# Optimization experiments

Hardware: AMD Instinct MI355X
Metric: run time of the kernel (lower is better)

Reference implementation:

```python
import jax, jax.numpy as jnp
from jax import lax


D_MODEL = 1024
BATCH = 8
SEQ = 4096
DEPTH = 2

CTX_LEN = 256
GRID_W = 64
N_BRANCH = 4
BR_W = D_MODEL // N_BRANCH
HEAD_DIM = 64
HEADS = BR_W // HEAD_DIM
N_PARTS = 12
P_IN = N_PARTS * BR_W
CHUNK = 64
GLA_LR = 16
GLA_NORMALIZER = 16.0
RWKV_DECAY_LR = 64
RWKV_A_LR = 64
RWKV_G_LR = 160
D_FF = 2816
ROPE_BASE = 10000.0
EPS = 1e-6


def _rmsnorm(x, g):
    xf = x.astype(jnp.float32)
    y = xf * lax.rsqrt(jnp.mean(xf * xf, axis=-1, keepdims=True) + EPS)
    return y.astype(x.dtype) * g


def _head_norm(o, g, center):
    of = o.astype(jnp.float32)
    if center:
        of = of - jnp.mean(of, axis=-1, keepdims=True)
    of = of * lax.rsqrt(jnp.mean(of * of, axis=-1, keepdims=True) + EPS)
    B, T, H, d = o.shape
    return of.reshape(B, T, H * d) * g


def _heads(x):
    B, T, _ = x.shape
    return x.reshape(B, T, HEADS, HEAD_DIM).transpose(0, 2, 1, 3)


def _unheads(x):
    return x.transpose(0, 2, 1, 3)


def _to_chunks(x):
    B, H, T, d = x.shape
    return x.reshape(B, H, T // CHUNK, CHUNK, d).transpose(2, 0, 1, 3, 4)


def _from_chunks(x):
    N, B, H, C, d = x.shape
    return x.transpose(1, 2, 0, 3, 4).reshape(B, H, N * C, d)


def _neighbours(x):
    xp = jnp.pad(x, ((0, 0), (1, 1), (0, 0)))
    return xp[:, :-2], xp[:, 2:]


def _dwconv3(x, w):
    prev, nxt = _neighbours(x)
    return prev * w[0] + x * w[1] + nxt * w[2]


def _axial_rope(T):
    rows = T // GRID_W
    row = jnp.repeat(jnp.arange(rows, dtype=jnp.float32), GRID_W)
    col = jnp.tile(jnp.arange(GRID_W, dtype=jnp.float32), rows)
    n_freq = HEAD_DIM // 4
    inv = ROPE_BASE ** (-jnp.arange(n_freq, dtype=jnp.float32) / n_freq)
    ang = jnp.concatenate([row[:, None] * inv, col[:, None] * inv], axis=-1)
    return jnp.cos(ang), jnp.sin(ang)


def _rope(x, cos, sin):
    half = x.shape[-1] // 2
    x1, x2 = x[..., :half], x[..., half:]
    return jnp.concatenate([x1 * cos - x2 * sin, x1 * sin + x2 * cos], axis=-1)


def _gla_scan(q, k, v, log_a, s0, reverse):
    if s0 is None:
        s0 = jnp.zeros(q.shape[:2] + (q.shape[-1], v.shape[-1]), jnp.float32)
    if reverse:
        q, k, v, log_a = (jnp.flip(t, axis=2) for t in (q, k, v, log_a))
    tri = jnp.tril(jnp.ones((CHUNK, CHUNK), dtype=bool))[:, :, None]

    def step(s, inp):
        qc, kc, vc, ac = inp
        b = jnp.cumsum(ac, axis=2)
        diff = b[:, :, :, None, :] - b[:, :, None, :, :]
        decay = jnp.where(tri, jnp.exp(jnp.where(tri, diff, 0.0)), 0.0)
        scores = jnp.einsum('bhid,bhjd,bhijd->bhij', qc, kc, decay)
        o = (jnp.einsum('bhij,bhje->bhie', scores, vc)
             + jnp.einsum('bhid,bhde->bhie', qc * jnp.exp(b), s))
        b_end = b[:, :, -1:, :]
        s = (jnp.swapaxes(jnp.exp(b_end), 2, 3) * s
             + jnp.einsum('bhjd,bhje->bhde', kc * jnp.exp(b_end - b), vc))
        return s, o

    s, o = lax.scan(step, s0, tuple(_to_chunks(t) for t in (q, k, v, log_a)))
    o = _from_chunks(o)
    if reverse:
        o = jnp.flip(o, axis=2)
    return o, s


def _ret_log_decay(direction):
    expo = -5.0 - jnp.arange(HEADS, dtype=jnp.float32)
    if direction == 1:
        expo = expo[::-1]
    return jnp.log1p(-jnp.exp2(expo))


def _ret_scan(q, k, v, log_g, s0, reverse):
    if s0 is None:
        s0 = jnp.zeros(q.shape[:2] + (q.shape[-1], v.shape[-1]), jnp.float32)
    if reverse:
        q, k, v = (jnp.flip(t, axis=2) for t in (q, k, v))
    pos = jnp.arange(CHUNK, dtype=jnp.float32)
    rel = pos[:, None] - pos[None, :]
    tri = rel >= 0
    dmat = jnp.where(tri, jnp.exp(jnp.where(tri, rel, 0.0) * log_g[:, None, None]), 0.0)
    q_dec = jnp.exp((pos + 1.0) * log_g[:, None])[:, :, None]
    k_dec = jnp.exp((CHUNK - 1.0 - pos) * log_g[:, None])[:, :, None]
    c_dec = jnp.exp(CHUNK * log_g)[:, None, None]

    def step(s, inp):
        qc, kc, vc = inp
        scores = jnp.einsum('bhid,bhjd->bhij', qc, kc) * dmat
        o = (jnp.einsum('bhij,bhje->bhie', scores, vc)
             + jnp.einsum('bhid,bhde->bhie', qc * q_dec, s))
        s = c_dec * s + jnp.einsum('bhjd,bhje->bhde', kc * k_dec, vc)
        return s, o

    s, o = lax.scan(step, s0, tuple(_to_chunks(t) for t in (q, k, v)))
    o = _from_chunks(o)
    if reverse:
        o = jnp.flip(o, axis=2)
    return o, s


def _rwkv_scan(r, w, k, v, a, b, s0, reverse):
    if s0 is None:
        B, T, H, d = r.shape
        s0 = jnp.zeros((B, H, d, d), jnp.float32)
    xs = tuple(jnp.moveaxis(t, 1, 0) for t in (r, w, k, v, a, b))
    if reverse:
        xs = tuple(jnp.flip(t, axis=0) for t in xs)

    def step(s, inp):
        rt, wt, kt, vt, at, bt = inp
        sa = jnp.einsum('bhvk,bhk->bhv', s, at)
        s = (s * wt[:, :, None, :] + sa[..., None] * bt[:, :, None, :]
             + vt[..., None] * kt[:, :, None, :])
        return s, jnp.einsum('bhvk,bhk->bhv', s, rt)

    s, ys = lax.scan(step, s0, xs)
    if reverse:
        ys = jnp.flip(ys, axis=0)
    return jnp.moveaxis(ys, 0, 1), s


def _bidir(scan_fn, lat_dirs, ctx_dirs):
    out_l = 0.0
    out_c = 0.0
    for dr in range(2):
        oc, sc = scan_fn(*ctx_dirs[dr], None, dr == 1)
        ol, _ = scan_fn(*lat_dirs[dr], sc, dr == 1)
        out_l = out_l + ol
        out_c = out_c + oc
    return out_l, out_c


def _gla_feats(h, q, k, v, lp):
    f32 = jnp.float32
    q = _heads(q).astype(f32) * HEAD_DIM ** -0.5
    k = _heads(k).astype(f32)
    v = _heads(v).astype(f32)
    dirs = []
    for dr in range(2):
        z = (h @ lp['gla_wa1'][dr]) @ lp['gla_wa2'][dr] + lp['gla_ba'][dr]
        log_a = _heads(jax.nn.log_sigmoid(z.astype(f32)) / GLA_NORMALIZER)
        dirs.append((q, k, v, log_a))
    return dirs


def _ret_feats(q, k, v, rope):
    f32 = jnp.float32
    q = _heads(q).astype(f32)
    k = _heads(k).astype(f32) * HEAD_DIM ** -0.5
    v = _heads(v).astype(f32)
    if rope is not None:
        q = _rope(q, *rope)
        k = _rope(k, *rope)
    return [(q, k, v, _ret_log_decay(dr)) for dr in range(2)]


def _rwkv_feats(h, r, k, v, lp):
    f32 = jnp.float32
    B, T, _ = h.shape
    shp = (B, T, HEADS, HEAD_DIM)
    r, k, v = jnp.split(_dwconv3(jnp.concatenate([r, k, v], axis=-1), lp['rwkv_conv']), 3, axis=-1)
    prev, nxt = _neighbours(h)
    xx = 0.5 * (prev + nxt) - h
    xw = h + xx * lp['rwkv_mu'][0]
    xa = h + xx * lp['rwkv_mu'][1]
    xg = h + xx * lp['rwkv_mu'][2]
    g = jax.nn.sigmoid(xg @ lp['rwkv_g1']) @ lp['rwkv_g2']
    kk = (k * lp['rwkv_kk']).astype(f32).reshape(shp)
    kk = kk * lax.rsqrt(jnp.sum(kk * kk, axis=-1, keepdims=True) + EPS)
    r4 = r.astype(f32).reshape(shp)
    v4 = v.astype(f32).reshape(shp)
    rk = lp['rwkv_rk'].reshape(HEADS, HEAD_DIM)
    dirs = []
    bonus = 0.0
    for dr in range(2):
        w_raw = -jax.nn.softplus(-(lp['rwkv_w0'][dr] + jnp.tanh(xw @ lp['rwkv_w1'][dr]) @ lp['rwkv_w2'][dr])) - 0.5
        decay = jnp.exp(-jnp.exp(w_raw.astype(f32))).reshape(shp)
        a = jax.nn.sigmoid(lp['rwkv_a0'][dr] + (xa @ lp['rwkv_a1'][dr]) @ lp['rwkv_a2'][dr]).astype(f32)
        kd = (k.astype(f32) * (1.0 + (a - 1.0) * lp['rwkv_ka'])).reshape(shp)
        a4 = a.reshape(shp)
        dirs.append((r4, decay, kd, v4, -kk, kk * a4))
        bonus = bonus + jnp.sum(r4 * kd * rk, axis=-1, keepdims=True) * v4
    return dirs, bonus, g


def _fourier(f):
    B, T, _ = f.shape
    fg = f.astype(jnp.float32).reshape(B, T, HEADS, HEAD_DIM)
    return jnp.real(jnp.fft.fft2(fg, axes=(1, 3), norm='ortho')).reshape(B, T, BR_W)


def _branch_outputs(parts, o_gla, o_ret, y_rwkv, bonus, g_rwkv, lp):
    f32 = jnp.float32
    dt = parts[0].dtype
    B, T, _ = parts[0].shape
    gla = _head_norm(_unheads(o_gla), lp['gla_gn'], False) * jax.nn.silu(parts[3].astype(f32))
    ret = _head_norm(_unheads(o_ret), lp['ret_gn'], True) * jax.nn.silu(parts[7].astype(f32))
    rwkv = (_head_norm(y_rwkv, lp['rwkv_gn'], True) + bonus.reshape(B, T, BR_W)) * g_rwkv.astype(f32)
    fnet = _fourier(parts[11])
    return [t.astype(dt) for t in (gla, ret, rwkv, fnet)]


def _merge(h, outs, lp):
    z = 0.0
    for i in range(N_BRANCH):
        gate = jax.nn.sigmoid(h @ lp['w_gate'][i] + lp['b_gate'][i])
        z = z + gate * (outs[i] @ lp['w_br'][i])
    return z @ lp['w_out']


def _hybrid_mixer(h, hc, lp, rope, need_ctx):
    pl = jnp.split(h @ lp['w_in'], N_PARTS, axis=-1)
    pc = jnp.split(hc @ lp['w_in'], N_PARTS, axis=-1)
    o_gla, o_gla_c = _bidir(_gla_scan, _gla_feats(h, pl[0], pl[1], pl[2], lp),
                            _gla_feats(hc, pc[0], pc[1], pc[2], lp))
    o_ret, o_ret_c = _bidir(_ret_scan, _ret_feats(pl[4], pl[5], pl[6], rope),
                            _ret_feats(pc[4], pc[5], pc[6], None))
    rl_dirs, rl_bonus, rl_g = _rwkv_feats(h, pl[8], pl[9], pl[10], lp)
    rc_dirs, rc_bonus, rc_g = _rwkv_feats(hc, pc[8], pc[9], pc[10], lp)
    y_rwkv, y_rwkv_c = _bidir(_rwkv_scan, rl_dirs, rc_dirs)
    y = _merge(h, _branch_outputs(pl, o_gla, o_ret, y_rwkv, rl_bonus, rl_g, lp), lp)
    if not need_ctx:
        return y, None
    yc = _merge(hc, _branch_outputs(pc, o_gla_c, o_ret_c, y_rwkv_c, rc_bonus, rc_g, lp), lp)
    return y, yc


def _conv_ffn(h, lp):
    a, u = jnp.split(h @ lp['ffn_up'], 2, axis=-1)
    a = _dwconv3(a, lp['ffn_conv']) + lp['ffn_conv_b']
    return (jax.nn.silu(a) * u) @ lp['ffn_down']


def _modulation(cvec, w, b):
    return jnp.split(jax.nn.silu(cvec) @ w + b, 6, axis=-1)


def setup_inputs(seed: int = 0) -> dict:
    key = jax.random.key(seed)
    keys = jax.random.split(key, 40)
    L, D, F = DEPTH, D_MODEL, D_FF
# ... rest of the reference not shown
```

## Files before the change

### kernel.hip

```cpp
#include <hip/hip_runtime.h>
#include <hip/hip_cooperative_groups.h>
#include <cstdio>
namespace cg = cooperative_groups;

#ifndef USE_COOP
#define USE_COOP 1
#endif

#define LAS __attribute__((address_space(3)))
typedef unsigned short bf16_t;
typedef short bf16x8 __attribute__((ext_vector_type(8)));
typedef float f32x4 __attribute__((ext_vector_type(4)));
typedef unsigned u32x4 __attribute__((ext_vector_type(4)));
typedef unsigned u32x2 __attribute__((ext_vector_type(2)));

constexpr int DM = 1024, NBATCH = 8, TL = 4096, TC = 256, NLAYER = 2;
constexpr int NHB = 4;
constexpr int RLH = NHB * TL;
constexpr int RCH = NHB * TC;
constexpr int RH = RLH + RCH;
constexpr int N1 = 4352, NMAIN = 2816, NAUX = 1536, K2 = 512, N2 = 1792, DFF = 2816;
constexpr float EPSF = 1e-6f;
constexpr int NWG_SCAN = 192;

constexpr size_t al256(size_t x) { return (x + 255) & ~(size_t)255; }
constexpr size_t WS_W1T = 0;
constexpr size_t WS_WGT = WS_W1T + (size_t)N1 * 1024 * 2;
constexpr size_t WS_W2T = WS_WGT + (size_t)4096 * 1024 * 2;
constexpr size_t WS_WBRT = WS_W2T + (size_t)N2 * K2 * 2;
constexpr size_t WS_WOUTT = WS_WBRT + (size_t)4 * 1024 * 256 * 2;
constexpr size_t WS_WUPT = WS_WOUTT + (size_t)1024 * 1024 * 2;
constexpr size_t WS_WDNT = WS_WUPT + (size_t)5632 * 1024 * 2;
constexpr size_t WS_CMAT = WS_WDNT + (size_t)1024 * 2816 * 2;
constexpr size_t WS_SMAT = WS_CMAT + (size_t)2048 * 2048 * 2;
constexpr size_t WS_MODP = WS_SMAT + (size_t)2048 * 2048 * 2;
constexpr size_t WS_MOD = WS_MODP + (size_t)16 * 2 * 9 * 6144 * 4;
constexpr size_t WS_ROPE = WS_MOD + (size_t)2 * 9 * 6144 * 4;
constexpr size_t WS_XCTX = WS_ROPE + (size_t)4096 * 32 * 2 * 4;
constexpr size_t WS_GR2048 = WS_XCTX + (size_t)2048 * 1024 * 4;
constexpr size_t WS_GC = WS_GR2048 + (size_t)4 * 256 * 4;
constexpr size_t WS_NYQP = WS_GC + (size_t)4 * 256 * 512 * 2;
constexpr size_t WS_ERT = WS_NYQP + (size_t)4 * 32 * 256 * 4;
constexpr size_t WS_OIT = WS_ERT + (size_t)1024 * 2048 * 2;
constexpr size_t WS_FC = WS_OIT + (size_t)1024 * 2048 * 2;
constexpr size_t WS_FS = WS_FC + (size_t)2048 * 1024 * 4;
constexpr size_t WS_BAR = WS_FS + (size_t)2048 * 1024 * 4;
constexpr size_t WS_HB = WS_BAR + 16384;
constexpr size_t WS_BIG = WS_HB + (size_t)RH * 1024 * 2;
constexpr size_t ARR2 = (size_t)RH * 256 * 2, ARR4 = (size_t)RH * 256 * 4;
constexpr size_t WS_PMAIN = WS_BIG;
constexpr size_t WS_PRE2 = WS_PMAIN + (size_t)RH * NMAIN * 2;
constexpr size_t WS_SCIN = WS_PRE2 + (size_t)RH * N2 * 2;
constexpr size_t WS_PAUX = WS_SCIN;
constexpr size_t WS_A2 = WS_PAUX + (size_t)RH * NAUX * 2;
constexpr size_t WS_RW_R = WS_SCIN, WS_RW_V = WS_RW_R + ARR2, WS_RW_NKK = WS_RW_V + ARR2, WS_RW_B = WS_RW_NKK + ARR2  ,
                 WS_RW_KD = WS_RW_B + 2 * ARR2  , WS_RW_W = WS_RW_KD + 2 * ARR2  , WS_GA = WS_RW_W + 2 * ARR4  ,
                 WS_GRW = WS_GA + 2 * ARR4, WS_BONUS = WS_GRW + ARR2, WS_SCIN_END = WS_BONUS + ARR4;
constexpr size_t WS_SO = WS_PRE2;
constexpr size_t WS_OUTS = WS_SCIN;
constexpr size_t WS_Z = WS_OUTS + (size_t)RH * 1024 * 2;
constexpr size_t WS_GBUF = WS_PMAIN;
constexpr size_t WS_U = WS_PMAIN;
constexpr size_t WS_ACT = WS_U + (size_t)RH * 5632 * 2;
constexpr size_t WS_END = (WS_SCIN_END > WS_ACT + (size_t)RH * 2816 * 2) ? WS_SCIN_END : WS_ACT + (size_t)RH * 2816 * 2;
static_assert(6 * ARR2 <= (size_t)RH * N2 * 2, "scan outs fit PRE2");
static_assert(WS_Z + (size_t)RH * 1024 * 2 <= WS_GRW, "outs+z inside dead scan inputs");
static_assert(WS_GBUF + (size_t)RH * 4096 * 2 <= WS_SCIN, "gbuf fits");
static_assert(WS_A2 + (size_t)RH * K2 * 2 <= WS_SCIN_END, "a2 fits");

constexpr int LDS_BYTES = 131072 + 8192;

struct KArgs {
    const float* in[37];
    float* out;
    unsigned char* ws;
    int step_lo, step_hi;
};
struct Params { float* out; unsigned char* ws; };

extern __shared__ __attribute__((aligned(16))) unsigned char g_shm[];
#define IN(k) (((const float* const*)(g_shm + 131072))[k])

__device__ __forceinline__ int get_tid() { int t = threadIdx.x; asm volatile("" : "+v"(t)); return t; }
__device__ __forceinline__ float bf2f(bf16_t b) { return __uint_as_float(((unsigned)b) << 16); }
__device__ __forceinline__ bf16_t f2bf(float f) { unsigned u = __float_as_uint(f); u += 0x7FFFu + ((u >> 16) & 1u); return (bf16_t)(u >> 16); }
__device__ __forceinline__ unsigned cvt_pk_bf16(float lo, float hi) { unsigned r; asm volatile("v_cvt_pk_bf16_f32 %0, %1, %2" : "=v"(r) : "v"(lo), "v"(hi)); return r; }
__device__ __forceinline__ float sigmoidf_(float x) { return __builtin_amdgcn_rcpf(1.0f + __expf(-x)); }
__device__ __forceinline__ float siluf_(float x) { return x * sigmoidf_(x); }
__device__ __forceinline__ float softplusf_(float x) { return fmaxf(x, 0.f) + log1pf(__expf(-fabsf(x))); }
__device__ __forceinline__ float wave_sum(float v) {
#pragma unroll
    for (int o = 32; o > 0; o >>= 1) v += __shfl_xor(v, o, 64);
    return v;
}
template <int CTRL> __device__ __forceinline__ float dpp_f(float x) { return __int_as_float(__builtin_amdgcn_update_dpp(0, __float_as_int(x), CTRL, 0xF, 0xF, false)); }
__device__ __forceinline__ float row16_allsum(float x) {
    x += dpp_f<0x128>(x); x += dpp_f<0x124>(x); x += dpp_f<0x122>(x); x += dpp_f<0x121>(x); return x;
}
__device__ __forceinline__ void rowinfo(int r, int& isctx, int& bl, int& t) {
    if (r < RLH) { isctx = 0; bl = r >> 12; t = r & 4095; } else { const int rc = r - RLH; isctx = 1; bl = rc >> 8; t = rc & 255; }
}
__device__ __forceinline__ float* xrow_ptr(const Params& p, int half, int r) {
    int isctx, bl, t; rowinfo(r, isctx, bl, t); const int b = half * NHB + bl;
    return isctx ? ((float*)(p.ws + WS_XCTX) + ((size_t)b * TC + t) * DM) : (p.out + ((size_t)b * TL + t) * DM);
}

constexpr int BM = 256, BN = 128, BK = 64, HTB = 128 * BK * 2, STG = 3 * HTB, NXCD = 8, WGM = 8;
__device__ __forceinline__ int lds_byte(int r, int c) { const int st = (r >> 4) * 2 + (c >> 5), rr = r & 15, cc = c & 31, ob = rr * 64 + cc * 2; return st * 1024 + (ob ^ (((ob >> 9) & 1) << 5)); }
__device__ __forceinline__ void stage_rc(int b, int& R, int& C) { const int st = b / 1024, sb = b % 1024, swz = sb ^ (((sb >> 9) & 1) << 5); R = (st >> 1) * 16 + swz / 64; C = (st & 1) * 32 + (swz % 64) / 2; }
__device__ __forceinline__ int perm32(int rho) { const int n = rho >> 4, i = rho & 15; return 8 * (i >> 2) + 4 * n + (i & 3); }

struct Unit { int pm, pn, seg; };
struct Sched {
    int nM, nN, nseg, ntiles, G, c;
    __device__ void init(int M, int N, int nseg_, int G_, int c_) { nM = M / BM; nN = N / BN; nseg = nseg_; ntiles = nM * nN; G = G_; c = c_; }
    __device__ bool next(int i, Unit& u) const {
        const int ti = i / nseg; const long L = (long)ti * G + c; if (L >= ntiles) return false;
        u.seg = i - ti * nseg;
// ... 265 lines not shown
    }
    bf16_t* ert = (bf16_t*)(p.ws + WS_ERT); bf16_t* oit = (bf16_t*)(p.ws + WS_OIT);
    for (int id = blockIdx.x; id < 1024; id += gridDim.x) {
        const int kt = id & 31, ntile = (id >> 5) & 3, ri = (id >> 7) & 1, bl = id >> 8; const int k0 = kt * 64, n0 = ntile * 64;
        { const int j = tid & 63, i0 = tid >> 6;
#pragma unroll
          for (int q = 0; q < 8; ++q) { const int i = i0 + 8 * q, k = k0 + i; const float x = bf2f(paux[(size_t)(bl * TL + k) * NAUX + ri * 256 + n0 + j]);
              float xm = 0.f; if (k > 0) xm = bf2f(paux[(size_t)(bl * TL + (4096 - k)) * NAUX + ri * 256 + n0 + j]);
              shf[i * 65 + j] = ri ? (x - xm) : (x + xm); } }
        __syncthreads();
        { const int n = tid >> 3, kk = (tid & 7) * 8; float v[8];
#pragma unroll
          for (int q = 0; q < 8; ++q) v[q] = shf[(kk + q) * 65 + n];
          u32x4 w; w.x = cvt_pk_bf16(v[0], v[1]); w.y = cvt_pk_bf16(v[2], v[3]); w.z = cvt_pk_bf16(v[4], v[5]); w.w = cvt_pk_bf16(v[6], v[7]);
          *(u32x4*)((ri ? oit : ert) + (size_t)(bl * 256 + n0 + n) * 2048 + k0 + kk) = w; }
        __syncthreads();
    }
    const size_t gt = (size_t)blockIdx.x * 512 + tid, gn = (size_t)gridDim.x * 512;
    { bf16_t* gc = (bf16_t*)(p.ws + WS_GC); for (size_t i = gt; i < (size_t)RCH * 512; i += gn) { const int rc = (int)(i >> 9), c = (int)(i & 511); gc[i] = paux[(size_t)(RLH + rc) * NAUX + c]; } }
    { float* g2 = (float*)(p.ws + WS_GR2048); for (size_t i = gt; i < (size_t)NHB * 256; i += gn) { const int bl = (int)(i >> 8), n = (int)(i & 255); g2[i] = bf2f(paux[(size_t)(bl * TL + 2048) * NAUX + n]); } }
    { float* ny = (float*)(p.ws + WS_NYQP); for (size_t i = gt; i < (size_t)NHB * 32 * 256; i += gn) { const int n = (int)(i & 255), s = (int)((i >> 8) & 31), bl = (int)(i >> 13); float a = 0.f;
          for (int tt = 0; tt < 128; ++tt) { const int t = s * 128 + tt; const float x = bf2f(paux[(size_t)(bl * TL + t) * NAUX + n]); a += (tt & 1) ? -x : x; } ny[i] = a; } }
}

__device__ void ph_prepB(const Params& p, int l) {
    const int wv = get_tid() >> 6, d = get_tid() & 63;
    bf16_t* pm = (bf16_t*)(p.ws + WS_PMAIN); const bf16_t* pre2 = (const bf16_t*)(p.ws + WS_PRE2);
    bf16_t* oR = (bf16_t*)(p.ws + WS_RW_R); bf16_t* oV = (bf16_t*)(p.ws + WS_RW_V); bf16_t* oN = (bf16_t*)(p.ws + WS_RW_NKK);
    bf16_t* oB = (bf16_t*)(p.ws + WS_RW_B); bf16_t* oKD = (bf16_t*)(p.ws + WS_RW_KD); float* oW = (float*)(p.ws + WS_RW_W); float* oGA = (float*)(p.ws + WS_GA);
    bf16_t* oG = (bf16_t*)(p.ws + WS_GRW); float* oBo = (float*)(p.ws + WS_BONUS);
    const float* cw = IN(14) + (size_t)l * 3 * 768; const float* ropec = (const float*)(p.ws + WS_ROPE); const float* ropes = ropec + 4096 * 32;
    const size_t AE = (size_t)RH * 256;
    for (int it = blockIdx.x * 8 + wv; it < RH * 4; it += gridDim.x * 8) {
        const int r = it >> 2, h = it & 3, c = h * 64 + d;
        int isctx, bl, t; rowinfo(r, isctx, bl, t); const int slen = isctx ? TC : TL; const bool hp = t > 0, hn = t < slen - 1;
        const bf16_t* pc = pm + (size_t)r * NMAIN; const bf16_t* pp = pc - NMAIN; const bf16_t* pn = pc + NMAIN;
        float rkv[3];
#pragma unroll
        for (int j = 0; j < 3; ++j) { const int col = 2048 + j * 256 + c; const int wc = j * 256 + c;
            rkv[j] = (hp ? bf2f(pp[col]) : 0.f) * cw[wc] + bf2f(pc[col]) * cw[768 + wc] + (hn ? bf2f(pn[col]) : 0.f) * cw[1536 + wc]; }
        const float rr = rkv[0], kc = rkv[1], vc = rkv[2];
        float kk = kc * IN(24)[l * 256 + c]; const float ssq = wave_sum(kk * kk); kk *= rsqrtf(ssq + EPSF);
        const float ka = IN(25)[l * 256 + c], rk = IN(26)[l * 256 + c];
        const bf16_t* q2 = pre2 + (size_t)r * N2; float bonus = 0.f; const size_t o = (size_t)r * 256 + c;
#pragma unroll
        for (int dr = 0; dr < 2; ++dr) {
            const float u = IN(16)[(l * 2 + dr) * 256 + c] + bf2f(q2[dr * 256 + c]);
            const float wraw = -softplusf_(-u) - 0.5f; const float dec = __expf(-__expf(wraw));
            const float a = sigmoidf_(IN(19)[(l * 2 + dr) * 256 + c] + bf2f(q2[512 + dr * 256 + c]));
            const float kd = kc * (1.0f + (a - 1.0f) * ka); const float bb = kk * a;
            bonus += wave_sum(rr * kd * rk) * vc;
            oW[dr * AE + o] = dec; oB[dr * AE + o] = f2bf(bb); oKD[dr * AE + o] = f2bf(kd);
            const float z = bf2f(q2[1280 + dr * 256 + c]) + IN(11)[(l * 2 + dr) * 256 + c];
            oGA[dr * AE + o] = __expf(-softplusf_(-z) * (1.0f / 16.0f));
        }
        oR[o] = f2bf(rr); oV[o] = f2bf(vc); oN[o] = f2bf(-kk); oBo[o] = bonus; oG[o] = q2[1024 + c];
        if (!isctx) {
            const float cs = ropec[t * 32 + (d & 31)], sn = ropes[t * 32 + (d & 31)];
#pragma unroll
            for (int j = 0; j < 2; ++j) { bf16_t* e = pm + (size_t)r * NMAIN + 1024 + j * 256 + c; const float x = bf2f(*e); const float y = __shfl_xor(x, 32, 64);
                const float ov = (d < 32) ? (x * cs - y * sn) : (y * sn + x * cs); *e = f2bf(ov); }
        }
    }
}

template <int MIX  >
__device__ void scan_body(const Params& p, int seq, int rhalf, unsigned char* shm) {
    const int tid = get_tid(), wv = tid >> 6, lane = tid & 63, rrow = lane >> 4, ks = lane & 15;
    const int bl = seq >> 3, h = (seq >> 1) & 3, dr = seq & 1;
    const int rowl = wv * 4 + rrow;
    const int row = rhalf * 32 + rowl;
    const size_t AE = (size_t)RH * 256;
    float* buf = (float*)shm;
    float* ybuf = (float*)(shm + 98304);
    const int sst = tid >> 4, sc4 = (tid & 15) * 4;
    const bf16_t* pm = (const bf16_t*)(p.ws + WS_PMAIN);
    float gam = 1.0f; if (MIX == 2) { const int hh = dr ? (3 - h) : h; gam = 1.0f - exp2f(-5.0f - (float)hh); }
    f32x4 st = (f32x4){0.f, 0.f, 0.f, 0.f};
    f32x4 rg[6];
    constexpr int NCH = (TC + TL) / 32;
    auto tokrow = [&](int pidx) -> int { if (pidx < TC) { const int tt = dr ? (TC - 1 - pidx) : pidx; return RLH + bl * TC + tt; } const int q = pidx - TC; const int tt = dr ? (TL - 1 - q) : q; return bl * TL + tt; };
    auto ld_bf4 = [&](const bf16_t* base, size_t off) -> f32x4 { const u32x2 w = *(const u32x2*)(base + off); f32x4 v; v[0] = __uint_as_float(w.x << 16); v[1] = __uint_as_float(w.x & 0xFFFF0000u); v[2] = __uint_as_float(w.y << 16); v[3] = __uint_as_float(w.y & 0xFFFF0000u); return v; };
    auto load_regs = [&](int ch) {
        const int r = tokrow(ch * 32 + sst); const int c = h * 64 + sc4;
        if (MIX == 0) { const size_t o = (size_t)r * 256 + c;
            rg[0] = ld_bf4((const bf16_t*)(p.ws + WS_RW_NKK), o); rg[1] = *(const f32x4*)((const float*)(p.ws + WS_RW_W) + dr * AE + o);
            rg[2] = ld_bf4((const bf16_t*)(p.ws + WS_RW_B), dr * AE + o); rg[3] = ld_bf4((const bf16_t*)(p.ws + WS_RW_KD), dr * AE + o);
            rg[4] = ld_bf4((const bf16_t*)(p.ws + WS_RW_R), o); rg[5] = ld_bf4((const bf16_t*)(p.ws + WS_RW_V), o);
        } else if (MIX == 1) { const size_t o = (size_t)r * NMAIN + c;
            rg[1] = *(const f32x4*)((const float*)(p.ws + WS_GA) + dr * AE + (size_t)r * 256 + c);
            rg[3] = ld_bf4(pm, o + 256); rg[4] = ld_bf4(pm, o); rg[5] = ld_bf4(pm, o + 512);
        } else { const size_t o = (size_t)r * NMAIN + 1024 + c;
            rg[3] = ld_bf4(pm, o + 256); rg[4] = ld_bf4(pm, o); rg[5] = ld_bf4(pm, o + 512); }
    };
    auto store_lds = [&](int b) {
        float* bb = buf + (size_t)b * 6 * 2048 + sst * 64 + sc4;
        if (MIX == 0) { *(f32x4*)(bb) = rg[0]; *(f32x4*)(bb + 2 * 2048) = rg[2]; }
        if (MIX != 2) *(f32x4*)(bb + 1 * 2048) = rg[1];
        *(f32x4*)(bb + 3 * 2048) = rg[3]; *(f32x4*)(bb + 4 * 2048) = rg[4]; *(f32x4*)(bb + 5 * 2048) = rg[5];
    };
    bf16_t* outb = (bf16_t*)(p.ws + WS_SO) + (size_t)((MIX == 0 ? 4 : (MIX == 1 ? 0 : 2)) + dr) * AE;
    load_regs(0); store_lds(0); __syncthreads();
    for (int ch = 0; ch < NCH; ++ch) {
        if (ch + 1 < NCH) load_regs(ch + 1);
        const float* bb = buf + (size_t)(ch & 1) * 6 * 2048; float* yb = ybuf + (ch & 1) * 1024;
#pragma unroll 2
        for (int s = 0; s < 32; ++s) {
            const float* bs = bb + s * 64 + ks * 4;
            const f32x4 kd = *(const f32x4*)(bs + 3 * 2048), rv = *(const f32x4*)(bs + 4 * 2048); const float vv = bb[5 * 2048 + s * 64 + row];
            if (MIX == 0) {
                const f32x4 a = *(const f32x4*)(bs), w = *(const f32x4*)(bs + 1 * 2048), b = *(const f32x4*)(bs + 2 * 2048);
                float sa = st[0] * a[0] + st[1] * a[1] + st[2] * a[2] + st[3] * a[3]; sa = row16_allsum(sa);
#pragma unroll
                for (int j = 0; j < 4; ++j) st[j] = st[j] * w[j] + (sa * b[j] + vv * kd[j]);
            } else if (MIX == 1) {
                const f32x4 w = *(const f32x4*)(bs + 1 * 2048);
#pragma unroll
                for (int j = 0; j < 4; ++j) st[j] = st[j] * w[j] + vv * kd[j];
            } else {
#pragma unroll
                for (int j = 0; j < 4; ++j) st[j] = st[j] * gam + vv * kd[j];
            }
            float y = st[0] * rv[0] + st[1] * rv[1] + st[2] * rv[2] + st[3] * rv[3]; y = row16_allsum(y);
            if (ks == 0) yb[s * 32 + rowl] = y;
        }
        if (ch + 1 < NCH) store_lds((ch + 1) & 1);
        __syncthreads();
        { const int s = tid >> 4, r2 = (tid & 15) * 2; const int r = tokrow(ch * 32 + s);
          const unsigned w = cvt_pk_bf16(yb[s * 32 + r2], yb[s * 32 + r2 + 1]);
          *(unsigned*)(outb + (size_t)r * 256 + h * 64 + rhalf * 32 + r2) = w; }
    }
}

__device__ void ph_branch(const Params& p, int l, int nrows, float* shf) {
    const int tid = get_tid(), wv = tid >> 6, d = tid & 63;
    if (tid < 256) { float s, c2; sincospif((float)tid * (1.0f / 128.0f), &s, &c2); shf[tid] = c2; shf[256 + tid] = s; }
    __syncthreads();
    const bf16_t* pm = (const bf16_t*)(p.ws + WS_PMAIN); const bf16_t* so = (const bf16_t*)(p.ws + WS_SO); const size_t AE = (size_t)RH * 256;
    const bf16_t* grw = (const bf16_t*)(p.ws + WS_GRW); const float* bon = (const float*)(p.ws + WS_BONUS);
    const float* fc = (const float*)(p.ws + WS_FC); const float* fs = (const float*)(p.ws + WS_FS); const float* g2048 = (const float*)(p.ws + WS_GR2048);
    const float* nyq = (const float*)(p.ws + WS_NYQP); const bf16_t* gc = (const bf16_t*)(p.ws + WS_GC);
    bf16_t* outs = (bf16_t*)(p.ws + WS_OUTS);
    for (int it = blockIdx.x * 8 + wv; it < nrows * 4; it += gridDim.x * 8) {
        const int r = it >> 2, h = it & 3, c = h * 64 + d; const size_t o = (size_t)r * 256 + c;
        int isctx, bl, t; rowinfo(r, isctx, bl, t);
        const bf16_t* pc = pm + (size_t)r * NMAIN;
        float og = bf2f(so[0 * AE + o]) + bf2f(so[1 * AE + o]);
        { const float ms = wave_sum(og * og) * (1.0f / 64.0f); og = og * rsqrtf(ms + EPSF) * IN(12)[l * 256 + c] * siluf_(bf2f(pc[768 + c])); }
        float orr = bf2f(so[2 * AE + o]) + bf2f(so[3 * AE + o]);
        { const float mean = wave_sum(orr) * (1.0f / 64.0f); orr -= mean; const float var = wave_sum(orr * orr) * (1.0f / 64.0f); orr = orr * rsqrtf(var + EPSF) * IN(13)[l * 256 + c] * siluf_(bf2f(pc[1792 + c])); }
        float ow = bf2f(so[4 * AE + o]) + bf2f(so[5 * AE + o]);
        { const float mean = wave_sum(ow) * (1.0f / 64.0f); ow -= mean; const float var = wave_sum(ow * ow) * (1.0f / 64.0f); ow = (ow * rsqrtf(var + EPSF) * IN(27)[l * 256 + c] + bon[o]) * bf2f(grw[o]); }
        float of;
        if (!isctx) {
            const float sg = (t & 1) ? -1.0f : 1.0f; const int col = bl * 256 + c;
            if (t < 2048) of = fc[(size_t)t * 1024 + col] + fs[(size_t)t * 1024 + col] + sg * g2048[col];
            else if (t == 2048) { float a = 0.f; for (int s = 0; s < 32; ++s) a += nyq[((size_t)bl * 32 + s) * 256 + c]; of = a; }
            else { const int t2 = 4096 - t; of = fc[(size_t)t2 * 1024 + col] - fs[(size_t)t2 * 1024 + col] + sg * g2048[col]; }
            of *= (1.0f / 512.0f);
        } else {
            float a = 0.f; const bf16_t* gb = gc + (size_t)bl * 256 * 512 + c;
            for (int tt = 0; tt < 256; ++tt) { const int m = (tt * t) & 255; a += shf[m] * bf2f(gb[(size_t)tt * 512]) + shf[256 + m] * bf2f(gb[(size_t)tt * 512 + 256]); }
            of = a * (1.0f / 128.0f);
        }
        bf16_t* orow = outs + (size_t)r * 1024 + c;
        orow[0] = f2bf(og); orow[256] = f2bf(orr); orow[512] = f2bf(ow); orow[768] = f2bf(of);
    }
}

__device__ void ph_act(const Params& p, int l, int nrows) {
    const size_t gt = (size_t)blockIdx.x * 512 + get_tid(), gn = (size_t)gridDim.x * 512;
    const bf16_t* U = (const bf16_t*)(p.ws + WS_U); bf16_t* A = (bf16_t*)(p.ws + WS_ACT);
    const float* cw = IN(33) + (size_t)l * 3 * DFF; const float* cb = IN(34) + (size_t)l * DFF;
    const size_t items = (size_t)nrows * 352;
    for (size_t it = gt; it < items; it += gn) {
        const int r = (int)(it / 352), j0 = (int)(it % 352) * 8;
        int isctx, bl, t; rowinfo(r, isctx, bl, t); const int slen = isctx ? TC : TL; const bool hp = t > 0, hn = t < slen - 1;
        const bf16_t* uc = U + (size_t)r * 5632 + j0;
        const u32x4 z4 = (u32x4){0u, 0u, 0u, 0u};
        const u32x4 ac = *(const u32x4*)uc, ap = hp ? *(const u32x4*)(uc - 5632) : z4, an = hn ? *(const u32x4*)(uc + 5632) : z4, uu = *(const u32x4*)(uc + 2816);
        float o[8];
#pragma unroll
        for (int j = 0; j < 8; ++j) { const unsigned wcur = ac[j >> 1], wp = ap[j >> 1], wn = an[j >> 1], wu = uu[j >> 1];
            const float xc = (j & 1) ? __uint_as_float(wcur & 0xFFFF0000u) : __uint_as_float(wcur << 16), xp = (j & 1) ? __uint_as_float(wp & 0xFFFF0000u) : __uint_as_float(wp << 16),
                        xn = (j & 1) ? __uint_as_float(wn & 0xFFFF0000u) : __uint_as_float(wn << 16), xu = (j & 1) ? __uint_as_float(wu & 0xFFFF0000u) : __uint_as_float(wu << 16);
            const float a = xp * cw[j0 + j] + xc * cw[DFF + j0 + j] + xn * cw[2 * DFF + j0 + j] + cb[j0 + j];
            o[j] = siluf_(a) * xu; }
        u32x4 w; w.x = cvt_pk_bf16(o[0], o[1]); w.y = cvt_pk_bf16(o[2], o[3]); w.z = cvt_pk_bf16(o[4], o[5]); w.w = cvt_pk_bf16(o[6], o[7]);
        *(u32x4*)(A + (size_t)r * DFF + j0) = w;
    }
}

#ifndef SUBMASK
#define SUBMASK 0x3FFF
#define ALLSTEPS 1
#endif
#define ON(s) (((SUBMASK) >> (s)) & 1)
constexpr int STEPS_PER_PASS = 14, NSTEPS = 2 + 4 * STEPS_PER_PASS + 1;

__device__ __forceinline__ void run_step(const Params& p, int step, unsigned char* shm) {
    float* shf = (float*)shm; LAS unsigned char* lds = (LAS unsigned char*)shm;
    const int G = gridDim.x, c = blockIdx.x;
#ifdef ALLSTEPS
    if (step == 0) { ph_setup(p, shf); return; }
    if (step == 1) { ph_modreduce(p); ph_wconv(p, 0, shf); return; }
    if (step == NSTEPS - 1) { ph_final(p); return; }
#endif
    const int ps = step - 2, pass = ps / STEPS_PER_PASS, sub = ps % STEPS_PER_PASS, l = pass >> 1, half = pass & 1;
    const bool need_ctx = (l == 0); const int Mpost = need_ctx ? RH : RLH;
    const float* modl = (const float*)(p.ws + WS_MOD) + (size_t)l * 9 * 6144;
    Sched S; Prob P; EpiU E{}; bool do_gemm = false;
    E.xlat = p.out; E.xctx = (float*)(p.ws + WS_XCTX); E.half = half; E.modl = modl;
    switch (sub) {
    case 0: if (ON(0)) { if (l == 1 && half == 0) ph_wconv(p, 1, shf); ph_norm(p, l, half, 0, RH); } break;
    case 1: if (ON(1)) { S.init(RH, N1, 1, G, c); P = Prob{(const bf16_t*)(p.ws + WS_HB), (const bf16_t*)(p.ws + WS_W1T), 1024, 1024, 16, 0, 0};
        E.mode = 0; E.O = p.ws + WS_PMAIN; E.O2 = p.ws + WS_PAUX; do_gemm = true; } break;
    case 2: if (ON(2)) ph_prepA(p, shf); break;
    case 3: if (ON(3)) { S.init(RH, N2, 1, G, c); P = Prob{(const bf16_t*)(p.ws + WS_A2), (const bf16_t*)(p.ws + WS_W2T), K2, K2, K2 / 64, 0, 0};
        E.mode = 1; E.O = p.ws + WS_PRE2; E.ldc = N2; do_gemm = true; } break;
    case 4: if (ON(4)) ph_prepB(p, l); break;
    case 5: if (ON(5)) { if (c < NWG_SCAN) { const int seq = c / 6, rem = c % 6, mix = rem >> 1, rhalf = rem & 1;
#ifndef REP_SCAN
#define REP_SCAN 1
#endif
            for (int rep = 0; rep < REP_SCAN; ++rep) { __syncthreads();
            if (mix == 0) scan_body<0>(p, seq, rhalf, shm); else if (mix == 1) scan_body<1>(p, seq, rhalf, shm); else scan_body<2>(p, seq, rhalf, shm); }
        } else {
            S.init(2048, 1024, 2, G - NWG_SCAN, c - NWG_SCAN);
            P = Prob{(const bf16_t*)(p.ws + WS_CMAT), (const bf16_t*)(p.ws + WS_ERT), 2048, 2048, 32, (size_t)2048 * 2048, (size_t)1024 * 2048};
            E.mode = 5; E.O = p.ws + WS_FC; E.ldc = 1024; E.seg_stride = (size_t)2048 * 1024; do_gemm = true; } }
        break;
    case 6: if (ON(6)) ph_branch(p, l, Mpost, shf); break;
    case 7: if (ON(7)) { S.init(Mpost, 4096, 1, G, c); P = Prob{(const bf16_t*)(p.ws + WS_HB), (const bf16_t*)(p.ws + WS_WGT), 1024, 1024, 16, 0, 0};
        E.mode = 2; E.O = p.ws + WS_GBUF; E.ldc = 4096; E.bias = IN(29) + (size_t)l * 4096; do_gemm = true; } break;
    case 8: if (ON(8)) { S.init(Mpost, 1024, 4, G, c); P = Prob{(const bf16_t*)(p.ws + WS_OUTS), (const bf16_t*)(p.ws + WS_WBRT), 1024, 256, 4, 256, (size_t)1024 * 256};
        E.mode = 3; E.O = p.ws + WS_Z; E.O2 = p.ws + WS_GBUF; do_gemm = true; } break;
    case 9: if (ON(9)) { S.init(Mpost, 1024, 1, G, c); P = Prob{(const bf16_t*)(p.ws + WS_Z), (const bf16_t*)(p.ws + WS_WOUTT), 1024, 1024, 16, 0, 0};
        E.mode = 4; E.gidx = 2; do_gemm = true; } break;
    case 10: if (ON(10)) ph_norm(p, l, half, 1, Mpost); break;
    case 11: if (ON(11)) { S.init(Mpost, 5632, 1, G, c); P = Prob{(const bf16_t*)(p.ws + WS_HB), (const bf16_t*)(p.ws + WS_WUPT), 1024, 1024, 16, 0, 0};
        E.mode = 1; E.O = p.ws + WS_U; E.ldc = 5632; do_gemm = true; } break;
    case 12: if (ON(12)) ph_act(p, l, Mpost); break;
    case 13: if (ON(13)) { S.init(Mpost, 1024, 1, G, c); P = Prob{(const bf16_t*)(p.ws + WS_ACT), (const bf16_t*)(p.ws + WS_WDNT), DFF, DFF, DFF / 64, 0, 0};
        E.mode = 4; E.gidx = 5; do_gemm = true; } break;
    }
#ifndef REP_GEMM
#define REP_GEMM 1
#endif
    if (do_gemm) { gemm_phase(lds, P, S, E);
        if (REP_GEMM > 1 && E.mode != 4 && sub != 5) for (int rep = 1; rep < REP_GEMM; ++rep) gemm_phase(lds, P, S, E); }
}


#define XB_TMO      128
#define XB_XCNT(j)  (256  + 64 * (j))
#define XB_XSUB(j)  (1280 + 64 * (j))
#define XB_XGEN(j)  (2304 + 64 * (j))
#define XB_TOP      3328
#define XB_TOPGEN   3392
#define XCD_BAR_WORDS 3456
#define XB_SPIN_CAP (1u << 22)
__device__ __forceinline__ unsigned xb_ld(unsigned* p)              { return __hip_atomic_load(p, __ATOMIC_RELAXED, __HIP_MEMORY_SCOPE_AGENT); }
__device__ __forceinline__ unsigned xb_add(unsigned* p, unsigned v) { return __hip_atomic_fetch_add(p, v, __ATOMIC_RELAXED, __HIP_MEMORY_SCOPE_AGENT); }
__device__ __forceinline__ unsigned xb_xcc_id() { return (unsigned)__builtin_amdgcn_s_getreg((3 << 11) | 20) & 0xFu; }
#define XB_SPIN(cond, bar) do { unsigned _sp = 0; while (cond) { __builtin_amdgcn_s_sleep(1); \
    if ((++_sp & 255u) == 0u) { if (xb_ld(&(bar)[XB_TMO])) break; if (_sp > XB_SPIN_CAP) { atomicAdd(&(bar)[XB_TMO], 1u); break; } } } } while (0)
struct XcdBarrier { unsigned* bar; unsigned x; volatile LAS unsigned* st; };
__device__ __forceinline__ XcdBarrier xcd_barrier_post(unsigned* bar, volatile LAS unsigned* st) {
    XcdBarrier b; b.bar = bar; b.x = xb_xcc_id(); b.st = st;
    if (threadIdx.x == 0) (void)xb_add(&bar[XB_XCNT(b.x)], 1u);
    return b;
}
__device__ __forceinline__ void xcd_barrier_complete(unsigned* bar, unsigned x, unsigned& nloc, unsigned& nx) {
    const unsigned G = gridDim.x * gridDim.y * gridDim.z;
    unsigned sum, cnt, mine, sp = 0u;
    for (;;) {
        sum = 0u; cnt = 0u; mine = 0u;
#pragma unroll
        for (unsigned j = 0; j < 16; ++j) { const unsigned c = xb_ld(&bar[XB_XCNT(j)]); sum += c; cnt += (c > 0u) ? 1u : 0u; mine = (j == x) ? c : mine; }
        if (sum == G) break;
// ... 78 lines not shown
```

Measured before the change: 10.77 ms.

## Replace per-token GLA and retention scans with chunked MFMA scans, rebalance RWKV workgroups

After: 10.15 ms. 1.06x faster.

```diff
diff --git a/kernel.hip b/kernel.hip
--- a/kernel.hip
+++ b/kernel.hip
@@ -56,14 +56,14 @@
 constexpr size_t WS_RW_R = WS_SCIN, WS_RW_V = WS_RW_R + ARR2, WS_RW_NKK = WS_RW_V + ARR2, WS_RW_B = WS_RW_NKK + ARR2  ,
                  WS_RW_KD = WS_RW_B + 2 * ARR2  , WS_RW_W = WS_RW_KD + 2 * ARR2  , WS_GA = WS_RW_W + 2 * ARR4  ,
                  WS_GRW = WS_GA + 2 * ARR4, WS_BONUS = WS_GRW + ARR2, WS_SCIN_END = WS_BONUS + ARR4;
-constexpr size_t WS_SO = WS_PRE2;
 constexpr size_t WS_OUTS = WS_SCIN;
 constexpr size_t WS_Z = WS_OUTS + (size_t)RH * 1024 * 2;
 constexpr size_t WS_GBUF = WS_PMAIN;
 constexpr size_t WS_U = WS_PMAIN;
 constexpr size_t WS_ACT = WS_U + (size_t)RH * 5632 * 2;
-constexpr size_t WS_END = (WS_SCIN_END > WS_ACT + (size_t)RH * 2816 * 2) ? WS_SCIN_END : WS_ACT + (size_t)RH * 2816 * 2;
-static_assert(6 * ARR2 <= (size_t)RH * N2 * 2, "scan outs fit PRE2");
+constexpr size_t WS_SO = (WS_SCIN_END > WS_ACT + (size_t)RH * 2816 * 2) ? WS_SCIN_END : WS_ACT + (size_t)RH * 2816 * 2;
+constexpr size_t WS_END = WS_SO + 6 * ARR2;
+static_assert(WS_END <= (size_t)536870912, "workspace budget (4 x the largest tensor)");
 static_assert(WS_Z + (size_t)RH * 1024 * 2 <= WS_GRW, "outs+z inside dead scan inputs");
 static_assert(WS_GBUF + (size_t)RH * 4096 * 2 <= WS_SCIN, "gbuf fits");
 static_assert(WS_A2 + (size_t)RH * K2 * 2 <= WS_SCIN_END, "a2 fits");
@@ -435,7 +435,7 @@
             bonus += wave_sum(rr * kd * rk) * vc;
             oW[dr * AE + o] = dec; oB[dr * AE + o] = f2bf(bb); oKD[dr * AE + o] = f2bf(kd);
             const float z = bf2f(q2[1280 + dr * 256 + c]) + IN(11)[(l * 2 + dr) * 256 + c];
-            oGA[dr * AE + o] = __expf(-softplusf_(-z) * (1.0f / 16.0f));
+            oGA[dr * AE + o] = -softplusf_(-z) * (1.0f / 16.0f);
         }
         oR[o] = f2bf(rr); oV[o] = f2bf(vc); oN[o] = f2bf(-kk); oBo[o] = bonus; oG[o] = q2[1024 + c];
         if (!isctx) {
@@ -447,71 +447,134 @@
     }
 }
 
-template <int MIX  >
-__device__ void scan_body(const Params& p, int seq, int rhalf, unsigned char* shm) {
+__device__ void scan_rwkv(const Params& p, int seq, int rq, unsigned char* shm) {
     const int tid = get_tid(), wv = tid >> 6, lane = tid & 63, rrow = lane >> 4, ks = lane & 15;
     const int bl = seq >> 3, h = (seq >> 1) & 3, dr = seq & 1;
-    const int rowl = wv * 4 + rrow;
-    const int row = rhalf * 32 + rowl;
+    const int rowl = (wv & 3) * 4 + rrow;
+    const int row = rq * 16 + rowl;
     const size_t AE = (size_t)RH * 256;
     float* buf = (float*)shm;
     float* ybuf = (float*)(shm + 98304);
     const int sst = tid >> 4, sc4 = (tid & 15) * 4;
-    const bf16_t* pm = (const bf16_t*)(p.ws + WS_PMAIN);
-    float gam = 1.0f; if (MIX == 2) { const int hh = dr ? (3 - h) : h; gam = 1.0f - exp2f(-5.0f - (float)hh); }
     f32x4 st = (f32x4){0.f, 0.f, 0.f, 0.f};
     f32x4 rg[6];
     constexpr int NCH = (TC + TL) / 32;
     auto tokrow = [&](int pidx) -> int { if (pidx < TC) { const int tt = dr ? (TC - 1 - pidx) : pidx; return RLH + bl * TC + tt; } const int q = pidx - TC; const int tt = dr ? (TL - 1 - q) : q; return bl * TL + tt; };
     auto ld_bf4 = [&](const bf16_t* base, size_t off) -> f32x4 { const u32x2 w = *(const u32x2*)(base + off); f32x4 v; v[0] = __uint_as_float(w.x << 16); v[1] = __uint_as_float(w.x & 0xFFFF0000u); v[2] = __uint_as_float(w.y << 16); v[3] = __uint_as_float(w.y & 0xFFFF0000u); return v; };
     auto load_regs = [&](int ch) {
-        const int r = tokrow(ch * 32 + sst); const int c = h * 64 + sc4;
-        if (MIX == 0) { const size_t o = (size_t)r * 256 + c;
-            rg[0] = ld_bf4((const bf16_t*)(p.ws + WS_RW_NKK), o); rg[1] = *(const f32x4*)((const float*)(p.ws + WS_RW_W) + dr * AE + o);
-            rg[2] = ld_bf4((const bf16_t*)(p.ws + WS_RW_B), dr * AE + o); rg[3] = ld_bf4((const bf16_t*)(p.ws + WS_RW_KD), dr * AE + o);
-            rg[4] = ld_bf4((const bf16_t*)(p.ws + WS_RW_R), o); rg[5] = ld_bf4((const bf16_t*)(p.ws + WS_RW_V), o);
-        } else if (MIX == 1) { const size_t o = (size_t)r * NMAIN + c;
-            rg[1] = *(const f32x4*)((const float*)(p.ws + WS_GA) + dr * AE + (size_t)r * 256 + c);
-            rg[3] = ld_bf4(pm, o + 256); rg[4] = ld_bf4(pm, o); rg[5] = ld_bf4(pm, o + 512);
-        } else { const size_t o = (size_t)r * NMAIN + 1024 + c;
-            rg[3] = ld_bf4(pm, o + 256); rg[4] = ld_bf4(pm, o); rg[5] = ld_bf4(pm, o + 512); }
+        const int r = tokrow(ch * 32 + sst); const int c = h * 64 + sc4; const size_t o = (size_t)r * 256 + c;
+        rg[0] = ld_bf4((const bf16_t*)(p.ws + WS_RW_NKK), o); rg[1] = *(const f32x4*)((const float*)(p.ws + WS_RW_W) + dr * AE + o);
+        rg[2] = ld_bf4((const bf16_t*)(p.ws + WS_RW_B), dr * AE + o); rg[3] = ld_bf4((const bf16_t*)(p.ws + WS_RW_KD), dr * AE + o);
+        rg[4] = ld_bf4((const bf16_t*)(p.ws + WS_RW_R), o); rg[5] = ld_bf4((const bf16_t*)(p.ws + WS_RW_V), o);
     };
     auto store_lds = [&](int b) {
         float* bb = buf + (size_t)b * 6 * 2048 + sst * 64 + sc4;
-        if (MIX == 0) { *(f32x4*)(bb) = rg[0]; *(f32x4*)(bb + 2 * 2048) = rg[2]; }
-        if (MIX != 2) *(f32x4*)(bb + 1 * 2048) = rg[1];
-        *(f32x4*)(bb + 3 * 2048) = rg[3]; *(f32x4*)(bb + 4 * 2048) = rg[4]; *(f32x4*)(bb + 5 * 2048) = rg[5];
+#pragma unroll
+        for (int v = 0; v < 6; ++v) *(f32x4*)(bb + v * 2048) = rg[v];
     };
-    bf16_t* outb = (bf16_t*)(p.ws + WS_SO) + (size_t)((MIX == 0 ? 4 : (MIX == 1 ? 0 : 2)) + dr) * AE;
+    bf16_t* outb = (bf16_t*)(p.ws + WS_SO) + (size_t)(4 + dr) * AE;
     load_regs(0); store_lds(0); __syncthreads();
     for (int ch = 0; ch < NCH; ++ch) {
         if (ch + 1 < NCH) load_regs(ch + 1);
-        const float* bb = buf + (size_t)(ch & 1) * 6 * 2048; float* yb = ybuf + (ch & 1) * 1024;
+        const float* bb = buf + (size_t)(ch & 1) * 6 * 2048; float* yb = ybuf + (ch & 1) * 512;
+        if (wv < 4) {
 #pragma unroll 2
-        for (int s = 0; s < 32; ++s) {
-            const float* bs = bb + s * 64 + ks * 4;
-            const f32x4 kd = *(const f32x4*)(bs + 3 * 2048), rv = *(const f32x4*)(bs + 4 * 2048); const float vv = bb[5 * 2048 + s * 64 + row];
-            if (MIX == 0) {
+            for (int s = 0; s < 32; ++s) {
+                const float* bs = bb + s * 64 + ks * 4;
                 const f32x4 a = *(const f32x4*)(bs), w = *(const f32x4*)(bs + 1 * 2048), b = *(const f32x4*)(bs + 2 * 2048);
+                const f32x4 kd = *(const f32x4*)(bs + 3 * 2048), rv = *(const f32x4*)(bs + 4 * 2048); const float vv = bb[5 * 2048 + s * 64 + row];
                 float sa = st[0] * a[0] + st[1] * a[1] + st[2] * a[2] + st[3] * a[3]; sa = row16_allsum(sa);
 #pragma unroll
                 for (int j = 0; j < 4; ++j) st[j] = st[j] * w[j] + (sa * b[j] + vv * kd[j]);
-            } else if (MIX == 1) {
-                const f32x4 w = *(const f32x4*)(bs + 1 * 2048);
-#pragma unroll
-                for (int j = 0; j < 4; ++j) st[j] = st[j] * w[j] + vv * kd[j];
-            } else {
-#pragma unroll
-                for (int j = 0; j < 4; ++j) st[j] = st[j] * gam + vv * kd[j];
+                float y = st[0] * rv[0] + st[1] * rv[1] + st[2] * rv[2] + st[3] * rv[3]; y = row16_allsum(y);
+                if (ks == 0) yb[s * 16 + rowl] = y;
             }
-            float y = st[0] * rv[0] + st[1] * rv[1] + st[2] * rv[2] + st[3] * rv[3]; y = row16_allsum(y);
-            if (ks == 0) yb[s * 32 + rowl] = y;
         }
         if (ch + 1 < NCH) store_lds((ch + 1) & 1);
         __syncthreads();
-        { const int s = tid >> 4, r2 = (tid & 15) * 2; const int r = tokrow(ch * 32 + s);
-          const unsigned w = cvt_pk_bf16(yb[s * 32 + r2], yb[s * 32 + r2 + 1]);
-          *(unsigned*)(outb + (size_t)r * 256 + h * 64 + rhalf * 32 + r2) = w; }
+        if (tid < 256) { const int s = tid >> 3, r2 = (tid & 7) * 2; const int r = tokrow(ch * 32 + s);
+          const unsigned w = cvt_pk_bf16(yb[s * 16 + r2], yb[s * 16 + r2 + 1]);
+          *(unsigned*)(outb + (size_t)r * 256 + h * 64 + rq * 16 + r2) = w; }
+    }
+}
+
+template <int MIX  >
+__device__ void scan_chunked(const Params& p, int seq, unsigned char* shm) {
+    const int tid = get_tid(), wv = tid >> 6, lane = tid & 63, fr = lane & 15, fq = lane >> 4;
+    const int bl = seq >> 3, h = (seq >> 1) & 3, dr = seq & 1;
+    constexpr int LD = 72;
+    bf16_t* Qt = (bf16_t*)shm; bf16_t* Kt = Qt + 64 * LD; bf16_t* KhT = Kt + 64 * LD; bf16_t* Vt = KhT + 64 * LD; bf16_t* Pm = Vt + 64 * LD; bf16_t* St = Pm + 64 * LD; bf16_t* Ot = St + 64 * LD;
+    float* Bc = (float*)(shm + 7 * 64 * LD * 2);
+    const size_t AE = (size_t)RH * 256;
+    const bf16_t* pm = (const bf16_t*)(p.ws + WS_PMAIN); const float* ga = (const float*)(p.ws + WS_GA) + dr * AE;
+    const int cbase = (MIX == 1) ? 0 : 1024;
+    float lg = 0.f; if (MIX == 2) { const int hh = dr ? (3 - h) : h; lg = log1pf(-exp2f(-5.0f - (float)hh)); }
+    bf16_t* outb = (bf16_t*)(p.ws + WS_SO) + (size_t)((MIX == 1 ? 0 : 2) + dr) * AE;
+    auto tokrow = [&](int pidx) -> int { if (pidx < TC) { const int tt = dr ? (TC - 1 - pidx) : pidx; return RLH + bl * TC + tt; } const int q = pidx - TC; const int tt = dr ? (TL - 1 - q) : q; return bl * TL + tt; };
+    f32x4 Sacc[2]; Sacc[0] = (f32x4){0.f, 0.f, 0.f, 0.f}; Sacc[1] = Sacc[0];
+    for (int i = tid; i < 64 * LD / 2; i += 512) ((unsigned*)St)[i] = 0u;
+    const int ti_ = tid >> 3, d8 = (tid & 7) * 8;
+    constexpr int NCHK = (TC + TL) / 64;
+    __syncthreads();
+    for (int ch = 0; ch < NCHK; ++ch) {
+        const int r = tokrow(ch * 64 + ti_);
+        __syncthreads();
+        if (MIX == 1) {
+            const f32x4 l0 = *(const f32x4*)(ga + (size_t)r * 256 + h * 64 + d8), l1 = *(const f32x4*)(ga + (size_t)r * 256 + h * 64 + d8 + 4);
+            *(f32x4*)(Bc + ti_ * 64 + d8) = l0; *(f32x4*)(Bc + ti_ * 64 + d8 + 4) = l1;
+            __syncthreads();
+            const int d = tid & 63, sg = tid >> 6;
+            float run = 0.f;
+#pragma unroll
+            for (int q = 0; q < 8; ++q) { run += Bc[(sg * 8 + q) * 64 + d]; Bc[(sg * 8 + q) * 64 + d] = run; }
+            __syncthreads();
+            float offs = 0.f; for (int s2 = 0; s2 < sg; ++s2) offs += Bc[(s2 * 8 + 7) * 64 + d];
+            __syncthreads();
+#pragma unroll
+            for (int q = 0; q < 8; ++q) Bc[(sg * 8 + q) * 64 + d] += offs;
+            __syncthreads();
+        }
+        {
+            const bf16_t* src = pm + (size_t)r * NMAIN + cbase + h * 64 + d8;
+            float qv[8], kv[8], vv[8]; unpack8(*(const u32x4*)(src), qv); unpack8(*(const u32x4*)(src + 256), kv); unpack8(*(const u32x4*)(src + 512), vv);
+            float qo[8], ko[8];
+#pragma unroll
+            for (int j = 0; j < 8; ++j) { float b, be; if (MIX == 1) { b = Bc[ti_ * 64 + d8 + j]; be = Bc[63 * 64 + d8 + j]; } else { b = (float)(ti_ + 1) * lg; be = 64.0f * lg; }
+                qo[j] = qv[j] * __expf(b); ko[j] = kv[j] * __expf(-b);
+                KhT[(d8 + j) * LD + ti_] = f2bf(kv[j] * __expf(be - b)); Vt[(d8 + j) * LD + ti_] = f2bf(vv[j]); }
+            u32x4 w; w.x = cvt_pk_bf16(qo[0], qo[1]); w.y = cvt_pk_bf16(qo[2], qo[3]); w.z = cvt_pk_bf16(qo[4], qo[5]); w.w = cvt_pk_bf16(qo[6], qo[7]); *(u32x4*)(Qt + ti_ * LD + d8) = w;
+            w.x = cvt_pk_bf16(ko[0], ko[1]); w.y = cvt_pk_bf16(ko[2], ko[3]); w.z = cvt_pk_bf16(ko[4], ko[5]); w.w = cvt_pk_bf16(ko[6], ko[7]); *(u32x4*)(Kt + ti_ * LD + d8) = w;
+        }
+        __syncthreads();
+#pragma unroll
+        for (int q = 0; q < 2; ++q) { const int t = wv * 2 + q, ti = t >> 2, tj = t & 3; f32x4 acc = (f32x4){0.f, 0.f, 0.f, 0.f};
+            {
+#pragma unroll
+                for (int kk = 0; kk < 2; ++kk) { const bf16x8 a = *(const bf16x8*)(Qt + (ti * 16 + fr) * LD + kk * 32 + fq * 8), b = *(const bf16x8*)(Kt + (tj * 16 + fr) * LD + kk * 32 + fq * 8);
+                    acc = __builtin_amdgcn_mfma_f32_16x16x32_bf16(a, b, acc, 0, 0, 0); } }
+#pragma unroll
+            for (int j = 0; j < 4; ++j) { const int i = ti * 16 + fq * 4 + j, jj = tj * 16 + fr; Pm[i * LD + jj] = f2bf((jj <= i) ? acc[j] : 0.f); } }
+        __syncthreads();
+#pragma unroll
+        for (int q = 0; q < 2; ++q) { const int t = wv * 2 + q, ti = t >> 2, te = t & 3; f32x4 acc = (f32x4){0.f, 0.f, 0.f, 0.f};
+#pragma unroll
+            for (int kk = 0; kk < 2; ++kk) { const bf16x8 a = *(const bf16x8*)(Pm + (ti * 16 + fr) * LD + kk * 32 + fq * 8), b = *(const bf16x8*)(Vt + (te * 16 + fr) * LD + kk * 32 + fq * 8);
+                acc = __builtin_amdgcn_mfma_f32_16x16x32_bf16(a, b, acc, 0, 0, 0);
+                const bf16x8 a2 = *(const bf16x8*)(Qt + (ti * 16 + fr) * LD + kk * 32 + fq * 8), b2 = *(const bf16x8*)(St + (te * 16 + fr) * LD + kk * 32 + fq * 8);
+                acc = __builtin_amdgcn_mfma_f32_16x16x32_bf16(a2, b2, acc, 0, 0, 0); }
+#pragma unroll
+            for (int j = 0; j < 4; ++j) { const int i = ti * 16 + fq * 4 + j; Ot[i * LD + te * 16 + fr] = f2bf(acc[j]); } }
+        __syncthreads();
+        *(u32x4*)(outb + (size_t)r * 256 + h * 64 + d8) = *(const u32x4*)(Ot + ti_ * LD + d8);
+#pragma unroll
+        for (int q = 0; q < 2; ++q) { const int t = wv * 2 + q, td = t >> 2, te = t & 3;
+#pragma unroll
+            for (int j = 0; j < 4; ++j) { const float be = (MIX == 1) ? Bc[63 * 64 + td * 16 + fq * 4 + j] : 64.0f * lg; Sacc[q][j] *= __expf(be); }
+#pragma unroll
+            for (int kk = 0; kk < 2; ++kk) { const bf16x8 a = *(const bf16x8*)(KhT + (td * 16 + fr) * LD + kk * 32 + fq * 8), b = *(const bf16x8*)(Vt + (te * 16 + fr) * LD + kk * 32 + fq * 8);
+                Sacc[q] = __builtin_amdgcn_mfma_f32_16x16x32_bf16(a, b, Sacc[q], 0, 0, 0); }
+            u32x2 w; w.x = (unsigned)f2bf(Sacc[q][0]) | ((unsigned)f2bf(Sacc[q][1]) << 16); w.y = (unsigned)f2bf(Sacc[q][2]) | ((unsigned)f2bf(Sacc[q][3]) << 16); *(u32x2*)(St + (te * 16 + fr) * LD + td * 16 + fq * 4) = w; }
+        __syncthreads();
     }
 }
 
@@ -602,13 +665,10 @@
     case 3: if (ON(3)) { S.init(RH, N2, 1, G, c); P = Prob{(const bf16_t*)(p.ws + WS_A2), (const bf16_t*)(p.ws + WS_W2T), K2, K2, K2 / 64, 0, 0};
         E.mode = 1; E.O = p.ws + WS_PRE2; E.ldc = N2; do_gemm = true; } break;
     case 4: if (ON(4)) ph_prepB(p, l); break;
-    case 5: if (ON(5)) { if (c < NWG_SCAN) { const int seq = c / 6, rem = c % 6, mix = rem >> 1, rhalf = rem & 1;
-#ifndef REP_SCAN
-#define REP_SCAN 1
-#endif
-            for (int rep = 0; rep < REP_SCAN; ++rep) { __syncthreads();
-            if (mix == 0) scan_body<0>(p, seq, rhalf, shm); else if (mix == 1) scan_body<1>(p, seq, rhalf, shm); else scan_body<2>(p, seq, rhalf, shm); }
-        } else {
+    case 5: if (ON(5)) {
+        if (c < 128) scan_rwkv(p, c >> 2, c & 3, shm);
+        else if (c < NWG_SCAN) { const int seq = (c - 128) >> 1; if ((c - 128) & 1) scan_chunked<2>(p, seq, shm); else scan_chunked<1>(p, seq, shm); }
+        else {
             S.init(2048, 1024, 2, G - NWG_SCAN, c - NWG_SCAN);
             P = Prob{(const bf16_t*)(p.ws + WS_CMAT), (const bf16_t*)(p.ws + WS_ERT), 2048, 2048, 32, (size_t)2048 * 2048, (size_t)1024 * 2048};
             E.mode = 5; E.O = p.ws + WS_FC; E.ldc = 1024; E.seg_stride = (size_t)2048 * 1024; do_gemm = true; } }
```
